# Performance work log

Hardware: AMD Instinct MI355X
Metric: run time of the kernel (lower is better)

The kernel has to match this reference:

```python
import math
import jax, jax.numpy as jnp
from jax import lax
import numpy as np

D_MODEL = 1024
BATCH = 2
SEQ = 8192
DEPTH = 2

GRID_W = 64
CTX_LEN = 256
NORM_EPS = 1e-6

ATT_HEADS = 8
ATT_KV_HEADS = 2
HEAD_DIM = 64
ATT_WIDTH = ATT_HEADS * HEAD_DIM
KV_WIDTH = ATT_KV_HEADS * HEAD_DIM
ROPE_THETA = 10000.0
ROPE_FREQS = HEAD_DIM // 4
Q_BLOCK = 128

CONV_WIDTH = 512

POOL_WIDTH = 512
POOL_WINDOWS = (2, 4, 8, 16)
POOL_GROUP = POOL_WIDTH // 4

SSD_HEADS = 8
SSD_HEAD_DIM = 64
SSD_WIDTH = SSD_HEADS * SSD_HEAD_DIM
SSD_GROUPS = 2
SSD_STATE = 64
SSD_CHUNK = 128
SSD_CONV_CH = SSD_WIDTH + 2 * SSD_GROUPS * SSD_STATE
DT_MIN = 1e-3
DT_MAX = 1e-1

N_BRANCH = 4
BRANCH_WIDTH = 512

D_FF = 2816

IN_SPLITS = (ATT_WIDTH, KV_WIDTH, KV_WIDTH,
             CONV_WIDTH, CONV_WIDTH, CONV_WIDTH,
             POOL_WIDTH,
             SSD_WIDTH, SSD_CONV_CH, 2 * SSD_HEADS,
             N_BRANCH * D_MODEL)
IN_DIM = 768 + 1536 + 512 + 512 + 768 + 16 + 4096


F32 = jnp.float32


def rms_norm(x, g):
    xf = x.astype(F32)
    y = xf * lax.rsqrt(jnp.mean(xf * xf, axis=-1, keepdims=True) + NORM_EPS)
    return (y * g.astype(F32)).astype(x.dtype)


def modulation(cond, w_mod, b_mod):
    m = jax.nn.silu(cond) @ w_mod + b_mod
    return jnp.split(m[..., None, :], 6, axis=-1)


def modulate(h, shift, scale):
    return h * (1 + scale) + shift


def conv3_centred(u, w):
    up = jnp.pad(u, ((0, 0), (1, 1), (0, 0)))
    return up[:, :-2] * w[0] + up[:, 1:-1] * w[1] + up[:, 2:] * w[2]


def split_in(proj):
    idx = [int(i) for i in np.cumsum(IN_SPLITS)[:-1]]
    return jnp.split(proj, idx, axis=-1)


def axial_rope_tables(n_tokens):
    rows = n_tokens // GRID_W
    row = jnp.repeat(jnp.arange(rows), GRID_W).astype(F32)
    col = jnp.tile(jnp.arange(GRID_W), rows).astype(F32)
    inv = ROPE_THETA ** (-jnp.arange(ROPE_FREQS, dtype=F32) / ROPE_FREQS)
    ang = jnp.stack([row[:, None] * inv, col[:, None] * inv], axis=1)
    return jnp.cos(ang), jnp.sin(ang)


def apply_axial_rope(t, cos, sin):
    b, n, h, d = t.shape
    tf = t.astype(F32).reshape(b, n, h, 2, 2, ROPE_FREQS)
    t1, t2 = tf[..., 0, :], tf[..., 1, :]
    cs, sn = cos[None, :, None], sin[None, :, None]
    out = jnp.stack([t1 * cs - t2 * sn, t1 * sn + t2 * cs], axis=-2)
    return out.reshape(b, n, h, d).astype(t.dtype)


def split_heads(t, n_heads):
    return t.reshape(t.shape[0], t.shape[1], n_heads, HEAD_DIM)


def gqa_attend(q, k, v):
    b, nq, h, dh = q.shape
    g = k.shape[2]
    qg = q.reshape(b, nq, g, h // g, dh)
    s = jnp.einsum('bqgrd,bkgd->bgrqk', qg, k).astype(F32) * (dh ** -0.5)
    p = jax.nn.softmax(s, axis=-1).astype(v.dtype)
    o = jnp.einsum('bgrqk,bkgd->bqgrd', p, v)
    return o.reshape(b, nq, h, dh)


def attention_branch(q, k, v, qc, kc, vc, q_norm, k_norm, with_ctx_out):
    b, n, _ = q.shape
    cos, sin = axial_rope_tables(n)
    q = apply_axial_rope(rms_norm(split_heads(q, ATT_HEADS), q_norm), cos, sin)
    k = apply_axial_rope(rms_norm(split_heads(k, ATT_KV_HEADS), k_norm), cos, sin)
    v = split_heads(v, ATT_KV_HEADS)
    kc = rms_norm(split_heads(kc, ATT_KV_HEADS), k_norm)
    vc = split_heads(vc, ATT_KV_HEADS)
    keys = jnp.concatenate([kc, k], axis=1)
    vals = jnp.concatenate([vc, v], axis=1)
    qb = q.reshape(b, n // Q_BLOCK, Q_BLOCK, ATT_HEADS, HEAD_DIM).transpose(1, 0, 2, 3, 4)
    out = lax.map(lambda blk: gqa_attend(blk, keys, vals), qb)
    out = out.transpose(1, 0, 2, 3, 4).reshape(b, n, ATT_WIDTH)
    out_c = None
    if with_ctx_out:
        qch = rms_norm(split_heads(qc, ATT_HEADS), q_norm)
        out_c = gqa_attend(qch, kc, vc).reshape(b, qc.shape[1], ATT_WIDTH)
    return out, out_c


def short_conv_branch(b_gate, c_gate, u, w_conv):
    return b_gate * conv3_centred(c_gate * u, w_conv)


def centred_pool_minus_self(u, window):
    n = u.shape[1]
    uf = u.astype(F32)
    cs = jnp.pad(jnp.cumsum(uf, axis=1), ((0, 0), (1, 0), (0, 0)))
    t = jnp.arange(n)
    lo = jnp.clip(t - window // 2, 0, n)
    hi = jnp.clip(t + window // 2, 0, n)
    mean = (cs[:, hi] - cs[:, lo]) / (hi - lo).astype(F32)[None, :, None]
    return (mean - uf).astype(u.dtype)


def pool_branch(u, w_pool, pool_scale):
    b, n, _ = u.shape
    groups = jnp.split(u, len(POOL_WINDOWS), axis=-1)
    pooled = jnp.stack([centred_pool_minus_self(g, w) for g, w in zip(groups, POOL_WINDOWS)], axis=-2)
    mixed = jnp.einsum('blgc,gcd->blgd', pooled, w_pool).reshape(b, n, POOL_WIDTH)
    return mixed * pool_scale


def segsum(a):
    t = a.shape[-1]
    rep = jnp.broadcast_to(a[..., :, None], a.shape + (t,))
    rep = jnp.where(jnp.tril(jnp.ones((t, t), bool), -1), rep, 0.0)
    s = jnp.cumsum(rep, axis=-2)
    return jnp.where(jnp.tril(jnp.ones((t, t), bool), 0), s, -jnp.inf)


def ssd_scan(x, dt, a_rate, bm, cm, h0):
    b, l, nh, p = x.shape
    g, n = bm.shape[2], bm.shape[3]
    r = nh // g
    nc, tt = l // SSD_CHUNK, SSD_CHUNK
    xdt = (x.astype(F32) * dt[..., None]).reshape(b, nc, tt, g, r, p)
    bc = bm.astype(F32).reshape(b, nc, tt, g, n)
    cc = cm.astype(F32).reshape(b, nc, tt, g, n)
    a = (dt * a_rate).reshape(b, nc, tt, g, r).transpose(0, 1, 3, 4, 2)
    a_cum = jnp.cumsum(a, axis=-1)
    cb = jnp.einsum('bclgn,bcsgn->bcgls', cc, bc)
    w = cb[:, :, :, None] * jnp.exp(segsum(a))
    y_diag = jnp.einsum('bcgrls,bcsgrp->bclgrp', w, xdt)
    decay_to_end = jnp.exp(a_cum[..., -1:] - a_cum)
    states = jnp.einsum('bcsgn,bcgrs,bcsgrp->bcgrpn', bc, decay_to_end, xdt)
    chunk_decay = jnp.exp(a_cum[..., -1])

    def step(h, inp):
        st, dec = inp
        return h * dec[..., None, None] + st, h

    h_final, h_prev = lax.scan(step, h0.reshape(b, g, r, p, n),
                               (jnp.moveaxis(states, 1, 0), jnp.moveaxis(chunk_decay, 1, 0)))
    h_prev = jnp.moveaxis(h_prev, 0, 1)
    y_off = jnp.einsum('bclgn,bcgrpn,bcgrl->bclgrp', cc, h_prev, jnp.exp(a_cum))
    y = (y_diag + y_off).reshape(b, l, nh, p)
    return y.astype(x.dtype), h_final.reshape(b, nh, p, n)


def ssd_prep(xbc, dt_raw, conv_w, conv_b, dt_bias):
    b, l, _ = xbc.shape
    xbc = jax.nn.silu(conv3_centred(xbc, conv_w) + conv_b)
    xs, bm, cm = jnp.split(xbc, [SSD_WIDTH, SSD_WIDTH + SSD_GROUPS * SSD_STATE], axis=-1)
    xs = xs.reshape(b, l, SSD_HEADS, SSD_HEAD_DIM)
    bm = bm.reshape(b, l, SSD_GROUPS, SSD_STATE)
    cm = cm.reshape(b, l, SSD_GROUPS, SSD_STATE)
    dt = jax.nn.softplus(dt_raw.astype(F32).reshape(b, l, 2, SSD_HEADS) + dt_bias.astype(F32))
    return xs, bm, cm, dt


def ssd_branch(z, xbc, dt_raw, zc, xbcc, dtc_raw, conv_w, conv_b, dt_bias, a_log, d_skip, norm_g,
               with_ctx_out):
    xs, bm, cm, dt = ssd_prep(xbc, dt_raw, conv_w, conv_b, dt_bias)
    xs_c, bm_c, cm_c, dt_c = ssd_prep(xbcc, dtc_raw, conv_w, conv_b, dt_bias)
    a_rate = -jnp.exp(a_log.astype(F32))
    b = xs.shape[0]
    y = d_skip[:, None] * xs
    y_c = d_skip[:, None] * xs_c
    for d, flip in enumerate((False, True)):
        f = (lambda t: jnp.flip(t, axis=1)) if flip else (lambda t: t)
        h0 = jnp.zeros((b, SSD_HEADS, SSD_HEAD_DIM, SSD_STATE), F32)
        yd_c, h_ctx = ssd_scan(f(xs_c), f(dt_c[:, :, d]), a_rate[d], f(bm_c), f(cm_c), h0)
        yd, _ = ssd_scan(f(xs), f(dt[:, :, d]), a_rate[d], f(bm), f(cm), h_ctx)
        y = y + f(yd)
        y_c = y_c + f(yd_c)
    out = rms_norm(y.reshape(z.shape) * jax.nn.silu(z), norm_g)
    out_c = rms_norm(y_c.reshape(zc.shape) * jax.nn.silu(zc), norm_g) if with_ctx_out else None
    return out, out_c


def merge_branches(branches, gate_logits, w_branch):
    b, n, _ = gate_logits.shape
    gates = jax.nn.sigmoid(gate_logits.astype(F32)).astype(gate_logits.dtype).reshape(b, n, N_BRANCH, D_MODEL)
    proj = jnp.einsum('blkc,kcd->blkd', jnp.stack(branches, axis=-2), w_branch)
    return jnp.sum(gates * proj, axis=-2)


def mixing_sublayer(h, hc, w_in, q_norm, k_norm, conv_short, pool_w, pool_scale,
                    ssd_conv_w, ssd_conv_b, ssd_dt_bias, ssd_a_log, ssd_d, ssd_norm,
                    w_branch, w_out, with_ctx_out):
    q, k, v, bg, cg, u, pu, z, xbc, dt, gl = split_in(h @ w_in)
    qc, kc, vc, bgc, cgc, uc, puc, zc, xbcc, dtc, glc = split_in(hc @ w_in)
    att, att_c = attention_branch(q, k, v, qc, kc, vc, q_norm, k_norm, with_ctx_out)
    ssd, ssd_c = ssd_branch(z, xbc, dt, zc, xbcc, dtc, ssd_conv_w, ssd_conv_b, ssd_dt_bias,
                            ssd_a_log, ssd_d, ssd_norm, with_ctx_out)
    y = merge_branches((att, short_conv_branch(bg, cg, u, conv_short),
                        pool_branch(pu, pool_w, pool_scale), ssd), gl, w_branch) @ w_out
    if not with_ctx_out:
        return y, None
    yc = merge_branches((att_c, short_conv_branch(bgc, cgc, uc, conv_short),
                         pool_branch(puc, pool_w, pool_scale), ssd_c), glc, w_branch) @ w_out
    return y, yc


def conv_ffn(h, w_up, w_conv, w_down):
    up = conv3_centred(h @ w_up, w_conv)
    g, v = jnp.split(up, 2, axis=-1)
    return (jax.nn.silu(g) * v) @ w_down


def setup_inputs(seed: int = 0) -> dict:
    key = jax.random.key(seed)
    ks = iter(jax.random.split(key, 40))

    def nrm(shape, scale):
        return jax.random.normal(next(ks), shape, F32) * scale

    def gain(shape):
        return 1.0 + 0.02 * jax.random.normal(next(ks), shape, F32)

    u = jax.random.uniform(next(ks), (DEPTH, 2, SSD_HEADS), F32)
    dt0 = jnp.exp(u * (math.log(DT_MAX) - math.log(DT_MIN)) + math.log(DT_MIN))
    ssd_dt_bias = dt0 + jnp.log(-jnp.expm1(-dt0))
    ssd_a_log = jnp.log(jax.random.uniform(next(ks), (DEPTH, 2, SSD_HEADS), F32, 1.0, 16.0))
    return {
        "x": nrm((BATCH, SEQ, D_MODEL), 1.0),
        "c": nrm((BATCH, D_MODEL), 1.0),
        "ctx": nrm((BATCH, CTX_LEN, D_MODEL), 1.0),
        "c_ctx": nrm((D_MODEL,), 1.0),
        "w_mod": nrm((DEPTH, D_MODEL, 6 * D_MODEL), 0.5 * D_MODEL ** -0.5),
        "b_mod": nrm((DEPTH, 6 * D_MODEL), 0.02),
        "norm_mix": gain((DEPTH, D_MODEL)),
        "w_in": nrm((DEPTH, D_MODEL, IN_DIM), D_MODEL ** -0.5),
# ... rest of the reference not shown
```

## Files before the change

kernel.hip:

```cpp
#include <hip/hip_runtime.h>
#include <hip/hip_cooperative_groups.h>
#include <stdint.h>
#include <stdio.h>
namespace cg = cooperative_groups;

typedef unsigned short u16;
typedef __attribute__((ext_vector_type(8))) short bf16x8;
typedef __attribute__((ext_vector_type(16))) float f32x16;
typedef __bf16 bf16x2_t __attribute__((ext_vector_type(2)));
typedef float f2_t __attribute__((ext_vector_type(2)));

#define DEV __device__ __forceinline__

constexpr int R = 16896;
constexpr int RB = 8448;
constexpr int PW = 4096;
constexpr int C_Q = 0, C_K = 512, C_BG = 768, C_CG = 1280, C_U = 1792, C_PU = 2304, C_Z = 2816, C_XS = 3328, C_BM = 3840, C_CM = 3968;
constexpr int C_YM = 1280;
constexpr int NTHR = 256;
constexpr int SMEM_BYTES = 77824;

constexpr size_t OFF_WT_IN = 0;
constexpr size_t OFF_WT_BR = OFF_WT_IN + (size_t)8208 * 1024 * 2;
constexpr size_t OFF_WT_OUT = OFF_WT_BR + (size_t)4 * 1024 * 512 * 2;
// ... 39 lines not shown
  f[0] = bflo(u.x); f[1] = bfhi(u.x); f[2] = bflo(u.y); f[3] = bfhi(u.y);
  f[4] = bflo(u.z); f[5] = bfhi(u.z); f[6] = bflo(u.w); f[7] = bfhi(u.w);
}
DEV uint4 pack8(const float* f) {
  uint4 u; u.x = pack2(f[0], f[1]); u.y = pack2(f[2], f[3]); u.z = pack2(f[4], f[5]); u.w = pack2(f[6], f[7]);
  return u;
}
DEV bf16x8 as_bf16x8(uint4 u) { union { uint4 a; bf16x8 b; } x; x.a = u; return x.b; }
DEV f32x16 mfma32(bf16x8 a, bf16x8 b, f32x16 c) { return __builtin_amdgcn_mfma_f32_32x32x16_bf16(a, b, c, 0, 0, 0); }
DEV int rowmap(int reg, int h) { return (reg & 3) + 8 * (reg >> 2) + 4 * h; }

DEV const float* xin_row(const Params& p, int r) {
  int b = r / RB, rr = r - b * RB;
  return rr < 256 ? p.ctx + ((size_t)(b * 256 + rr)) * 1024 : p.x + ((size_t)(b * 8192 + rr - 256)) * 1024;
}
DEV float* xres_row(const Params& p, int r) {
  int b = r / RB, rr = r - b * RB;
  return rr < 256 ? (float*)(p.ws + OFF_XC) + ((size_t)(b * 256 + rr)) * 1024 : p.out + ((size_t)(b * 8192 + rr - 256)) * 1024;
}
DEV int cond_of_row(int r) { int b = r / RB; return (r - b * RB) < 256 ? 2 : b; }

DEV bool tile_map(int j, int x, int Mt, int Nt, int& mt, int& nt) {
  int Mx = (Mt - x + 7) >> 3;
  int total = Mx * Nt;
  if (j >= total) return false;
  int full = Nt >> 3, per_full = Mx * 8;
  int mi, n;
  if (j < full * per_full) { int c = j / per_full; int rem = j - c * per_full; mi = rem >> 3; n = c * 8 + (rem & 7); }
  else { int rem = j - full * per_full; int wl = Nt - full * 8; mi = rem / wl; n = full * 8 + (rem - mi * wl); }
  mt = x + 8 * mi; nt = n;
  return true;
}

#define LAS3 __attribute__((address_space(3)))
template <int MI, int NI>
DEV void gemm_core(const u16* __restrict__ A, int lda, int arow0, int amax, const u16* __restrict__ Bt, int ldb, int brow0,
                   int brow1, int K, f32x16 (&acc)[MI][NI], char* smem) {
  const int t = tid(), lane = t & 63, w = t >> 6, wr = w >> 1, wc = w & 1, r = lane & 31, h = lane >> 5;
  constexpr int ASB = 4096 * MI, STB = 4096 * (MI + NI);
  const int lrow = lane >> 2, lp = lane & 3;
  unsigned oa[MI], ob[NI];
#pragma unroll
  for (int i = 0; i < MI; ++i) {
    int R_ = (w * MI + i) * 16 + lrow;
    int ar_ = arow0 + R_; ar_ = ar_ < 0 ? 0 : (ar_ > amax ? amax : ar_);
    oa[i] = (unsigned)ar_ * (unsigned)lda + (unsigned)((lp ^ ((R_ >> 2) & 3)) * 8);
  }
#pragma unroll
  for (int i = 0; i < NI; ++i) {
    int R_ = (w * NI + i) * 16 + lrow;
    int br_ = R_ < 64 ? brow0 + R_ : brow1 + R_ - 64;
    ob[i] = (unsigned)br_ * (unsigned)ldb + (unsigned)((lp ^ ((R_ >> 2) & 3)) * 8);
  }
  const int wu = __builtin_amdgcn_readfirstlane(w);
  char* sA_w = smem + wu * (1024 * MI);
  char* sB_w = smem + ASB + wu * (1024 * NI);
#pragma unroll
  for (int i = 0; i < MI; ++i) oa[i] *= 2u;
#pragma unroll
  for (int i = 0; i < NI; ++i) ob[i] *= 2u;
#define GLDS(stg, k0)                                                                                                    \
  {                                                                                                                      \
    char* da_ = sA_w + (stg) * STB;                                                                                      \
    char* db_ = sB_w + (stg) * STB;                                                                                      \
    const char* ga_ = (const char*)(A + (k0));                                                                           \
    const char* gb_ = (const char*)(Bt + (k0));                                                                          \
    _Pragma("unroll") for (int i = 0; i < MI; ++i)                                                                       \
        __builtin_amdgcn_global_load_lds((const void*)(ga_ + oa[i]), (LAS3 void*)(da_ + i * 1024), 16, 0, 0);            \
    _Pragma("unroll") for (int i = 0; i < NI; ++i)                                                                       \
        __builtin_amdgcn_global_load_lds((const void*)(gb_ + ob[i]), (LAS3 void*)(db_ + i * 1024), 16, 0, 0);            \
  }
  const int sw = (r >> 2) & 3;
  const int co0 = ((0 + h) ^ sw) << 4, co1 = ((2 + h) ^ sw) << 4;
  const int arow_b = (wr * 32 * MI + r) * 64;
  const int brow_b = ASB + (wc * 32 * NI + r) * 64;
  const int nk = K >> 5;
  GLDS(0, 0);
  GLDS(1, 32);
  int st = 0;
  for (int kt = 0; kt < nk; ++kt) {
    if (kt + 1 < nk) {
      if (MI + NI == 6) asm volatile("s_waitcnt vmcnt(6)" ::: "memory");
      else if (MI + NI == 4) asm volatile("s_waitcnt vmcnt(4)" ::: "memory");
      else asm volatile("s_waitcnt vmcnt(3)" ::: "memory");
    } else {
      asm volatile("s_waitcnt vmcnt(0)" ::: "memory");
    }
    __builtin_amdgcn_s_barrier();
    asm volatile("" ::: "memory");
    if (kt + 2 < nk) {
      int s2 = st + 2; s2 = s2 >= 3 ? s2 - 3 : s2;
      GLDS(s2, (kt + 2) << 5);
    }
    const char* cur = smem + st * STB;
#pragma unroll
    for (int ks = 0; ks < 2; ++ks) {
      const int co = ks == 0 ? co0 : co1;
      bf16x8 fb[NI];
#pragma unroll
      for (int ni = 0; ni < NI; ++ni) fb[ni] = *(const bf16x8*)(cur + brow_b + ni * 2048 + co);
#pragma unroll
      for (int mi = 0; mi < MI; ++mi) {
        bf16x8 fa = *(const bf16x8*)(cur + arow_b + mi * 2048 + co);
#pragma unroll
        for (int ni = 0; ni < NI; ++ni) acc[mi][ni] = mfma32(fa, fb[ni], acc[mi][ni]);
      }
    }
    st = st == 2 ? 0 : st + 1;
  }
  __syncthreads();
#undef GLDS
}

template <int MI, int NI>
DEV void zero_accm(f32x16 (&acc)[MI][NI]) {
#pragma unroll
  for (int a = 0; a < MI; ++a)
#pragma unroll
    for (int b = 0; b < NI; ++b)
#pragma unroll
      for (int i = 0; i < 16; ++i) acc[a][b][i] = 0.f;
}
template <int NI>
DEV void zero_acc(f32x16 (&acc)[2][NI]) { zero_accm<2, NI>(acc); }

DEV void mod_item(const Params& p, int item, char* smem) {
  int layer = item / 192, cgp = item - layer * 192;
  int t = tid(), kq = t >> 3, cq = t & 7;
  float* ssil = (float*)smem;
  float* red = ssil + 3 * 1024;
#pragma unroll
  for (int i = t; i < 3072; i += NTHR) {
    int a = i >> 10, k = i & 1023;
    float cv = a == 0 ? p.c[k] : (a == 1 ? p.c[1024 + k] : p.c_ctx[k]);
    ssil[i] = silu_f(cv);
  }
  __syncthreads();
  int col = cgp * 32 + cq * 4;
  const float* W = p.w_mod + (size_t)layer * 1024 * 6144 + col;
  float acc[3][4];
#pragma unroll
  for (int a = 0; a < 3; ++a)
#pragma unroll
    for (int b = 0; b < 4; ++b) acc[a][b] = 0.f;
#pragma unroll 1
  for (int k0 = kq * 32; k0 < kq * 32 + 32; k0 += 8) {
    float4 wv[8];
#pragma unroll
    for (int j = 0; j < 8; ++j) wv[j] = *(const float4*)(W + (size_t)(k0 + j) * 6144);
#pragma unroll
    for (int j = 0; j < 8; ++j) {
#pragma unroll
      for (int a = 0; a < 3; ++a) {
        float sv = ssil[a * 1024 + k0 + j];
        acc[a][0] += sv * wv[j].x; acc[a][1] += sv * wv[j].y; acc[a][2] += sv * wv[j].z; acc[a][3] += sv * wv[j].w;
      }
    }
  }
#pragma unroll
  for (int a = 0; a < 3; ++a)
#pragma unroll
    for (int b = 0; b < 4; ++b) red[(kq * 3 + a) * 32 + cq * 4 + b] = acc[a][b];
  __syncthreads();
  if (t < 96) {
    int a = t >> 5, cc = t & 31;
    float sum = 0.f;
// ... 570 lines not shown
#pragma unroll
    for (int pt = 0; pt < 2; ++pt) {
      f32x16 T;
#pragma unroll
      for (int i = 0; i < 16; ++i) T[i] = 0.f;
#pragma unroll
      for (int kk = 0; kk < 4; ++kk) {
        bf16x8 af = *(const bf16x8*)(sH + (pt * 32 + r) * 72 + kk * 16 + h * 8);
        T = mfma32(af, cf[kk], T);
      }
#pragma unroll
      for (int i = 0; i < 16; ++i) Y[pt][i] += T[i] * e;
    }
  }
#pragma unroll
  for (int d = 0; d < 2; ++d) {
    const float A_l = d == 0 ? Af_l : Ab_l;
    const float* sAd = sA + d * 128;
    const float* sDd = sD + d * 128;
#pragma unroll
    for (int st = 0; st < 4; ++st) {
      if (d == 0 ? (st > w) : (st < w)) continue;
      float wv[16];
#pragma unroll
      for (int reg = 0; reg < 16; ++reg) {
        int s = st * 32 + rowmap(reg, h);
        bool ok = d == 0 ? (s <= l) : (s >= l);
        float e = ok ? __expf(A_l - sAd[s]) * sDd[s] : 0.f;
        wv[reg] = X[st][reg] * e;
      }
#pragma unroll
      for (int sp = 0; sp < 2; ++sp) {
        bf16x8 bfrag = as_bf16x8(pack8(wv + sp * 8));
#pragma unroll
        for (int pt = 0; pt < 2; ++pt) {
          const u16* base = sXT + (pt * 32 + r) * ST + st * 32 + sp * 16 + 4 * h;
          uint2 lo = *(const uint2*)base, hi = *(const uint2*)(base + 8);
          uint4 ua; ua.x = lo.x; ua.y = lo.y; ua.z = hi.x; ua.w = hi.y;
          Y[pt] = mfma32(as_bf16x8(ua), bfrag, Y[pt]);
        }
      }
    }
  }
  u16* P = (u16*)(p.ws + OFF_P);
  const float dsk = p.ssd_d[layer * 8 + head];
  const int row = r0 + l;
  float ssq = 0.f;
  uint2 zpre[2][4];
#pragma unroll
  for (int pt = 0; pt < 2; ++pt)
#pragma unroll
    for (int q = 0; q < 4; ++q) zpre[pt][q] = *(const uint2*)(P + (size_t)row * PW + C_Z + head * 64 + pt * 32 + 8 * q + 4 * h);
#pragma unroll
  for (int pt = 0; pt < 2; ++pt)
#pragma unroll
    for (int q = 0; q < 4; ++q) {
      int p0 = pt * 32 + 8 * q + 4 * h;
      u16* zp = P + (size_t)row * PW + C_Z + head * 64 + p0;
      uint2 uz = zpre[pt][q];
      float z[4] = {bflo(uz.x), bfhi(uz.x), bflo(uz.y), bfhi(uz.y)};
      float gv[4];
#pragma unroll
      for (int i = 0; i < 4; ++i) {
        float xs = bf2f(sXT[(p0 + i) * ST + l]);
        float y = Y[pt][4 * q + i] + dsk * xs;
        gv[i] = y * silu_f(z[i]);
        ssq += gv[i] * gv[i];
      }
      uint2 uo; uo.x = pack2(gv[0], gv[1]); uo.y = pack2(gv[2], gv[3]);
      *(uint2*)zp = uo;
    }
  ssq += __shfl_xor(ssq, 32);
  if (h == 0) ((float*)(p.ws + OFF_SSQ))[(size_t)row * 8 + head] = ssq;
  __syncthreads();
}

DEV void attn_item(const Params& p, int b, int head, int qrow0, int nkeys, u16* outp, int ostride, char* smem) {
  u16* P = (u16*)(p.ws + OFF_P);
  const u16* VT = (const u16*)(p.ws + OFF_VT);
  const int t = tid(), lane = t & 63, w = t >> 6, r = lane & 31, h = lane >> 5;
  const int g = head >> 2;
  const u16* Kb = P + (size_t)(b * RB) * PW + C_K + g * 64;
  const u16* Vb = VT + (size_t)((b * 2 + g) * 64) * RB;
  bf16x8 qf[2][4];
#pragma unroll
  for (int qs = 0; qs < 2; ++qs)
#pragma unroll
    for (int kk = 0; kk < 4; ++kk)
      qf[qs][kk] = *(const bf16x8*)(P + (size_t)(qrow0 + w * 64 + qs * 32 + r) * PW + C_Q + head * 64 + kk * 16 + h * 8);
  f32x16 o[2][2];
  zero_acc<2>(o);
  float m[2] = {0.f, 0.f}, lsum[2] = {0.f, 0.f};
  u16* sbuf = (u16*)smem;
  const int c8 = (t & 7) * 8, ro = t >> 3;
  const u16* kp0 = Kb + (size_t)ro * PW + c8;
  const u16* vp0 = Vb + (size_t)ro * RB + c8;
  uint4 rk0 = *(const uint4*)(kp0), rk1 = *(const uint4*)(kp0 + (size_t)32 * PW);
  uint4 rv0 = *(const uint4*)(vp0), rv1 = *(const uint4*)(vp0 + (size_t)32 * RB);
  const int sofs = ro * 72 + c8;
  *(uint4*)(sbuf + sofs) = rk0;
  *(uint4*)(sbuf + sofs + 32 * 72) = rk1;
  *(uint4*)(sbuf + 64 * 72 + sofs) = rv0;
  *(uint4*)(sbuf + 64 * 72 + sofs + 32 * 72) = rv1;
  __syncthreads();
  const int ntile = nkeys >> 6;
  for (int kt = 0; kt < ntile; ++kt) {
    const bool more = kt + 1 < ntile;
    if (more) {
      int k0 = (kt + 1) << 6;
      rk0 = *(const uint4*)(kp0 + (size_t)k0 * PW);
      rk1 = *(const uint4*)(kp0 + (size_t)(k0 + 32) * PW);
      rv0 = *(const uint4*)(vp0 + k0);
      rv1 = *(const uint4*)(vp0 + (size_t)32 * RB + k0);
    }
    const u16* sK = sbuf + (kt & 1) * (128 * 72);
    const u16* sV = sK + 64 * 72;
    f32x16 s[2][2];
    const bool anym = __builtin_amdgcn_ballot_w64(m[0] != 0.f || m[1] != 0.f) != 0ull;
    if (anym) {
#pragma unroll
      for (int ks = 0; ks < 2; ++ks)
#pragma unroll
        for (int qs = 0; qs < 2; ++qs)
#pragma unroll
          for (int i = 0; i < 16; ++i) s[ks][qs][i] = -m[qs];
#pragma unroll
      for (int ks = 0; ks < 2; ++ks)
#pragma unroll
        for (int kk = 0; kk < 4; ++kk) {
          bf16x8 a = *(const bf16x8*)(sK + (ks * 32 + r) * 72 + kk * 16 + h * 8);
          const bf16x8 q0 = qf[0][kk], q1 = qf[1][kk];
          s[ks][0] = mfma32(a, q0, s[ks][0]);
          s[ks][1] = mfma32(a, q1, s[ks][1]);
        }
    } else {
      const f32x16 zero16 = {0.f, 0.f, 0.f, 0.f, 0.f, 0.f, 0.f, 0.f, 0.f, 0.f, 0.f, 0.f, 0.f, 0.f, 0.f, 0.f};
#pragma unroll
      for (int ks = 0; ks < 2; ++ks)
#pragma unroll
        for (int kk = 0; kk < 4; ++kk) {
          bf16x8 a = *(const bf16x8*)(sK + (ks * 32 + r) * 72 + kk * 16 + h * 8);
          const bf16x8 q0 = qf[0][kk], q1 = qf[1][kk];
          s[ks][0] = mfma32(a, q0, kk == 0 ? zero16 : s[ks][0]);
          s[ks][1] = mfma32(a, q1, kk == 0 ? zero16 : s[ks][1]);
        }
    }
    uint4 pf[2][2][2];
#pragma unroll
    for (int qs = 0; qs < 2; ++qs) {
      float rs = 0.f;
#pragma unroll
      for (int ks = 0; ks < 2; ++ks) {
        float pv[16];
#pragma unroll
        for (int i = 0; i < 16; ++i) { pv[i] = __builtin_amdgcn_exp2f(s[ks][qs][i]); rs += pv[i]; }
        pf[ks][0][qs] = pack8(pv);
        pf[ks][1][qs] = pack8(pv + 8);
      }
      if (__builtin_amdgcn_ballot_w64(!(rs < 1.0e9f)) != 0ull) {
        float mx = s[0][qs][0];
#pragma unroll
        for (int i = 1; i < 16; ++i) mx = fmaxf(mx, s[0][qs][i]);
#pragma unroll
        for (int i = 0; i < 16; ++i) mx = fmaxf(mx, s[1][qs][i]);
        mx = fmaxf(mx, __shfl_xor(mx, 32));
        const float d = fmaxf(mx - 8.f, 0.f);
        const float alpha = __builtin_amdgcn_exp2f(-d);
        m[qs] += d;
        lsum[qs] *= alpha;
#pragma unroll
        for (int i = 0; i < 16; ++i) { o[0][qs][i] *= alpha; o[1][qs][i] *= alpha; }
        rs = 0.f;
#pragma unroll
        for (int ks = 0; ks < 2; ++ks) {
          float pv[16];
#pragma unroll
          for (int i = 0; i < 16; ++i) { pv[i] = __builtin_amdgcn_exp2f(s[ks][qs][i] - d); rs += pv[i]; }
          pf[ks][0][qs] = pack8(pv);
          pf[ks][1][qs] = pack8(pv + 8);
        }
      }
      lsum[qs] += rs;
    }
#pragma unroll
    for (int ds = 0; ds < 2; ++ds)
#pragma unroll
      for (int ks = 0; ks < 2; ++ks)
#pragma unroll
        for (int sp = 0; sp < 2; ++sp) {
          bf16x8 a = *(const bf16x8*)(sV + (ds * 32 + r) * 72 + ks * 32 + sp * 16 + 8 * h);
          o[ds][0] = mfma32(a, as_bf16x8(pf[ks][sp][0]), o[ds][0]);
          o[ds][1] = mfma32(a, as_bf16x8(pf[ks][sp][1]), o[ds][1]);
        }
    if (more) {
      u16* nxt = sbuf + ((kt + 1) & 1) * (128 * 72);
      *(uint4*)(nxt + sofs) = rk0;
      *(uint4*)(nxt + sofs + 32 * 72) = rk1;
      *(uint4*)(nxt + 64 * 72 + sofs) = rv0;
      *(uint4*)(nxt + 64 * 72 + sofs + 32 * 72) = rv1;
    }
    __syncthreads();
  }
#pragma unroll
  for (int qs = 0; qs < 2; ++qs) {
    float lt = lsum[qs] + __shfl_xor(lsum[qs], 32);
    float inv = 1.f / lt;
    int row = qrow0 + w * 64 + qs * 32 + r;
#pragma unroll
    for (int ds = 0; ds < 2; ++ds)
#pragma unroll
      for (int q = 0; q < 4; ++q) {
        int d0 = ds * 32 + 8 * q + 4 * h;
        uint2 u; u.x = pack2(o[ds][qs][4 * q] * inv, o[ds][qs][4 * q + 1] * inv);
        u.y = pack2(o[ds][qs][4 * q + 2] * inv, o[ds][qs][4 * q + 3] * inv);
        *(uint2*)(outp + (size_t)row * ostride + head * 64 + d0) = u;
      }
  }
}

template <int NI>
DEV void merge_phase(const Params& p, int mode, char* smem) {
  const bool lat_only = mode == 1;
  u16* P = (u16*)(p.ws + OFF_P);
  const u16* H = (const u16*)(p.ws + OFF_H);
  const u16* WTI = (const u16*)(p.ws + OFF_WT_IN);
  const u16* WTB = (const u16*)(p.ws + OFF_WT_BR);
  const u16* PO = (const u16*)(p.ws + OFF_POOLED);
  const float* SSQ = (const float*)(p.ws + OFF_SSQ);
  const int x = bid() & 7, lb = bid() >> 3, nl = gridDim.x >> 3;
  int mt, nt;
  for (int j = lb;; j += nl) {
    if (mode == 3) {
      int tile = bid() + (j - lb) / nl * (int)gridDim.x;
      if (tile >= 4 * (16 / NI)) break;
      mt = 128 + tile / (16 / NI); nt = tile % (16 / NI);
    } else if (!tile_map(j, x, 128, 16 / NI, mt, nt)) break;
    const int t = tid(), lane = t & 63, w = t >> 6, wr = w >> 1, wc = w & 1, r = lane & 31, h = lane >> 5;
    const int m0 = lat_only ? (mt >> 6) * RB + 256 + (mt & 63) * 128 : mt * 128, n0 = nt * (64 * NI);
    f32x16 tot[2][NI];
    zero_accm<2, NI>(tot);
#pragma unroll 1
    for (int k = 0; k < 4; ++k) {
      unsigned gp[2][NI][8];
      {
        f32x16 gacc[2][NI];
        zero_accm<2, NI>(gacc);
        int br = 4112 + k * 1024 + n0;
        gemm_core<2, NI>(H, 1024, m0, R - 1, WTI, 1024, br, br + 64, 1024, gacc, smem);
#pragma unroll
        for (int a = 0; a < 2; ++a)
#pragma unroll
          for (int bq = 0; bq < NI; ++bq)
#pragma unroll
            for (int i = 0; i < 8; ++i) gp[a][bq][i] = pack2(sigmoid_f(gacc[a][bq][2 * i]), sigmoid_f(gacc[a][bq][2 * i + 1]));
      }
      f32x16 pacc[2][NI];
      zero_accm<2, NI>(pacc);
      const u16* A; int lda;
      if (k == 0) { A = P + C_Q; lda = PW; }
      else if (k == 1) { A = P + C_BG; lda = PW; }
      else if (k == 2) { A = PO; lda = 512; }
      else { A = P + C_Z; lda = PW; }
      gemm_core<2, NI>(A, lda, m0, R - 1, WTB + (size_t)k * 1024 * 512, 512, n0, n0 + 64, 512, pacc, smem);
      if (k == 3) {
        const float* sb = SSQ + (size_t)m0 * 8;
#pragma unroll
        for (int mi = 0; mi < 2; ++mi)
#pragma unroll
          for (int reg = 0; reg < 16; ++reg) {
            unsigned off = (unsigned)(wr * 64 + 4 * h + mi * 32 + (reg & 3) + 8 * (reg >> 2)) * 8;
            const float4* sp = (const float4*)(sb + off);
            float4 s0 = sp[0], s1 = sp[1];
            float ss = s0.x + s0.y + s0.z + s0.w + s1.x + s1.y + s1.z + s1.w;
            float rstd = rsqrtf(ss * (1.f / 512.f) + 1e-6f);
#pragma unroll
            for (int bq = 0; bq < NI; ++bq) pacc[mi][bq][reg] *= rstd;
          }
      }
#pragma unroll
      for (int a = 0; a < 2; ++a)
#pragma unroll
        for (int bq = 0; bq < NI; ++bq)
#pragma unroll
          for (int i = 0; i < 8; ++i) {
            tot[a][bq][2 * i] += bflo(gp[a][bq][i]) * pacc[a][bq][2 * i];
            tot[a][bq][2 * i + 1] += bfhi(gp[a][bq][i]) * pacc[a][bq][2 * i + 1];
          }
    }
    u16* tb = P + (size_t)m0 * PW + C_YM + n0 + wc * (32 * NI);
#pragma unroll
    for (int mi = 0; mi < 2; ++mi)
#pragma unroll
      for (int reg = 0; reg < 16; ++reg) {
        unsigned off = (unsigned)(wr * 64 + 4 * h + mi * 32 + (reg & 3) + 8 * (reg >> 2)) * PW + r;
#pragma unroll
        for (int bq = 0; bq < NI; ++bq) tb[off + bq * 32] = f2bf(tot[mi][bq][reg]);
      }
  }
}

template <int MI>
DEV void resid_gemm_phase(const Params& p, int layer, int which, bool from_input, char* smem) {
  const u16* P = (const u16*)(p.ws + OFF_P);
  const float* mod = (const float*)(p.ws + OFF_MOD);
  const int x = bid() & 7, lb = bid() >> 3, nl = gridDim.x >> 3;
  int mt, nt;
  for (int j = lb; tile_map(j, x, MI == 4 ? 64 : 128, 8, mt, nt); j += nl) {
    const int t = tid(), lane = t & 63, w = t >> 6, wr = w >> 1, wc = w & 1, r = lane & 31, h = lane >> 5;
    const int m0 = MI == 4 ? (mt >> 5) * RB + 256 + (mt & 31) * 256 : mt * 128, n0 = nt * 128;
    f32x16 acc[MI][2];
    zero_accm<MI, 2>(acc);
    if (which == 0) gemm_core<MI, 2>(P + C_YM, PW, m0, R - 1, (const u16*)(p.ws + OFF_WT_OUT), 1024, n0, n0 + 64, 1024, acc, smem);
    else gemm_core<MI, 2>(P, 2816, m0, R - 1, (const u16*)(p.ws + OFF_WT_DOWN), 2816, n0, n0 + 64, 2816, acc, smem);
    const int cond = cond_of_row(m0);
    const float* gate = mod + (size_t)(layer * 3 + cond) * 6144 + (which == 0 ? 2048 : 5120) + n0 + wc * 64;
    const float* sb = (from_input ? xin_row(p, m0) : xres_row(p, m0)) + n0 + wc * 64;
    float* db = xres_row(p, m0) + n0 + wc * 64;
    const float gv0 = gate[r], gv1 = gate[32 + r];
#pragma unroll
    for (int mi = 0; mi < MI; ++mi) {
      float x0[16], x1[16];
      const float* sbm = sb + (size_t)(wr * (32 * MI) + 4 * h + mi * 32) * 1024 + r;
      float* dbm = db + (size_t)(wr * (32 * MI) + 4 * h + mi * 32) * 1024 + r;
#pragma unroll
      for (int reg = 0; reg < 16; ++reg) {
        unsigned off = (unsigned)((reg & 3) + 8 * (reg >> 2)) * 1024;
        x0[reg] = sbm[off]; x1[reg] = sbm[off + 32];
      }
      __builtin_amdgcn_sched_barrier(0);
#pragma unroll
      for (int reg = 0; reg < 16; ++reg) {
        unsigned off = (unsigned)((reg & 3) + 8 * (reg >> 2)) * 1024;
        dbm[off] = x0[reg] + gv0 * acc[mi][0][reg];
        dbm[off + 32] = x1[reg] + gv1 * acc[mi][1][reg];
      }
      __builtin_amdgcn_sched_barrier(0);
    }
  }
  if (MI == 2) {
    const int S = which == 0 ? 16 : 11, Ksub = which == 0 ? 64 : 256;
    for (int li = bid(); li < 32 * S; li += gridDim.x) {
      const int t = tid(), lane = t & 63, w = t >> 6, wr = w >> 1, wc = w & 1, r = lane & 31, h = lane >> 5;
      const int tile = li / S, ks = li - tile * S;
      const int m0 = (128 + (tile >> 3)) * 128, n0 = (tile & 7) * 128, koff = ks * Ksub;
      f32x16 acc[2][2];
      zero_accm<2, 2>(acc);
      if (which == 0) gemm_core<2, 2>(P + C_YM + koff, PW, m0, R - 1, (const u16*)(p.ws + OFF_WT_OUT) + koff, 1024, n0, n0 + 64, Ksub, acc, smem);
      else gemm_core<2, 2>(P + koff, 2816, m0, R - 1, (const u16*)(p.ws + OFF_WT_DOWN) + koff, 2816, n0, n0 + 64, Ksub, acc, smem);
      const float* gate = mod + (size_t)(layer * 3 + 1) * 6144 + (which == 0 ? 2048 : 5120) + n0 + wc * 64;
      float* db = xres_row(p, m0) + n0 + wc * 64;
      const float gv0 = gate[r], gv1 = gate[32 + r];
#pragma unroll
      for (int mi = 0; mi < 2; ++mi)
#pragma unroll
        for (int reg = 0; reg < 16; ++reg) {
          unsigned off = (unsigned)(wr * 64 + 4 * h + mi * 32 + (reg & 3) + 8 * (reg >> 2)) * 1024 + r;
          atomicAdd(db + off, gv0 * acc[mi][0][reg]);
          atomicAdd(db + off + 32, gv1 * acc[mi][1][reg]);
          if ((reg & 3) == 3) __builtin_amdgcn_sched_barrier(0);
        }
    }
  }
}

DEV void ffn_up_phase(const Params& p, int layer, char* smem) {
  constexpr int MI = 4, TR = 64 * MI, SS = 136;
  u16* ACT = (u16*)(p.ws + OFF_P);
  const u16* H = (const u16*)(p.ws + OFF_H);
  const u16* WT = (const u16*)(p.ws + OFF_WT_UP);
  const float* fc = p.ffn_conv + (size_t)layer * 3 * 5632;
  u16* stg = (u16*)smem;
  const int x = bid() & 7, lb = bid() >> 3, nl = gridDim.x >> 3;
  int mt, nt;
  for (int j = lb; tile_map(j, x, 67, 44, mt, nt); j += nl) {
    const int t = tid(), lane = t & 63, w = t >> 6, wr = w >> 1, wc = w & 1, r = lane & 31, h = lane >> 5;
    const int mrow0 = mt * (TR - 2) - 1;
    f32x16 acc[MI][2];
// ... 77 lines not shown
    unsigned nloc = b.st[0], nx = b.st[1];
    if (nloc == 0u) { xcd_barrier_complete(bar, b.x, nloc, nx); b.st[0] = nloc; b.st[1] = nx; }
    const unsigned old = xb_add(&bar[XB_XSUB(b.x)], 1u);
    const unsigned gen = old / nloc;
    if (old + 1u == (gen + 1u) * nloc) {
      __builtin_amdgcn_fence(__ATOMIC_RELEASE, "agent");
      asm volatile("s_waitcnt vmcnt(0)" ::: "memory");
      const unsigned og = xb_add(&bar[XB_TOP], 1u);
      const unsigned tg = og / nx;
      if (og + 1u == (tg + 1u) * nx) xb_add(&bar[XB_TOPGEN], 1u);
      else XB_SPIN(xb_ld(&bar[XB_TOPGEN]) == tg, bar);
      __builtin_amdgcn_fence(__ATOMIC_ACQUIRE, "agent");
      xb_add(&bar[XB_XGEN(b.x)], 1u);
      asm volatile("s_waitcnt vmcnt(0)" ::: "memory");
    } else {
      XB_SPIN(xb_ld(&bar[XB_XGEN(b.x)]) == gen, bar);
      __builtin_amdgcn_fence(__ATOMIC_ACQUIRE, "agent");
      asm volatile("s_waitcnt vmcnt(0)" ::: "memory");
    }
  }
  __syncthreads();
}

#ifndef PROBE
#define PROBE 0
#endif
DEV void run_phase(const Params& p, int ph, char* smem, bool dup) {
  if (ph == 0) {
    for (int it = bid(); it < 384; it += gridDim.x) mod_item(p, it, smem);
    {
      float* cosT = (float*)(p.ws + OFF_ROPE);
      float* sinT = cosT + 128 * 16;
      for (int i = bid() * NTHR + tid(); i < 2048; i += gridDim.x * NTHR) {
        int pos = i >> 4, f = i & 15;
        float inv = powf(10000.f, -(float)f / 16.f);
        float ang = (float)pos * inv;
        cosT[i] = cosf(ang); sinT[i] = sinf(ang);
      }
    }
    convert_weights(p, 0, 0, smem);
    return;
  }
  if (ph == 21) { norm_phase(p, 0, 2, false); return; }
  const int layer = (ph - 1) / 10, q = (ph - 1) % 10;
  switch (q) {
    case 0:
      norm_phase(p, layer, 0, layer == 0);
      break;
    case 1: inproj_phase(p, layer, smem); break;
    case 2: {
      const int n1 = 2 * 66 * 8, n2 = R / 4;
      for (int it = bid(); it < n1 + 2 * n2; it += gridDim.x) {
        if (it < n1) ssd1_item(p, layer, it, smem);
        else if (it < n1 + n2) pooled_item(p, it - n1);
        else if (!dup) sconv_item(p, layer, it - n1 - n2);
      }
    } break;
    case 3: ssd2_phase(p); if (!dup) convert_weights(p, layer, 1, smem); break;
    case 4: {
      const int na = layer == 0 ? 512 + 16 : 512, ns = 2 * 66 * 8;
#pragma unroll 1
      for (int it = bid(); it < na; it += gridDim.x) {
        int b, head, qrow0, nkeys;
        if (it < 512) {
          int xx = it & 7, jj = it >> 3;
          b = xx >> 2;
          int g = (xx >> 1) & 1, sub = (xx & 1) * 64 + jj;
          head = g * 4 + (sub >> 5);
          qrow0 = b * RB + 256 + (sub & 31) * 256; nkeys = RB;
        } else {
          int jj = it - 512;
          b = jj >> 3; head = jj & 7; qrow0 = b * RB; nkeys = 256;
        }
        if (dup) attn_item(p, b, head, qrow0, nkeys, (u16*)p.out, 512, smem);
        else attn_item(p, b, head, qrow0, nkeys, (u16*)(p.ws + OFF_P) + C_Q, PW, smem);
      }
      if (dup) break;
#pragma unroll 1
      for (int it = (bid() + gridDim.x - (na % gridDim.x)) % gridDim.x; it < ns; it += gridDim.x) {
        if (layer == 1 && ((it % (66 * 8)) >> 3) < 2) continue;
        ssd3_item(p, layer, it, smem);
      }
    } break;
    case 5: if (layer == 0) { merge_phase<2>(p, 2, smem); merge_phase<1>(p, 3, smem); } else merge_phase<2>(p, 1, smem); break;
    case 6: if (layer == 0) resid_gemm_phase<2>(p, layer, 0, true, smem); else resid_gemm_phase<4>(p, layer, 0, false, smem); break;
    case 7: norm_phase(p, layer, 1, false); if (layer == 0 && !dup) convert_weights(p, 1, 0, smem); break;
    case 8: ffn_up_phase(p, layer, smem); break;
    case 9: if (layer == 0) resid_gemm_phase<2>(p, layer, 1, false, smem); else resid_gemm_phase<4>(p, layer, 1, false, smem); break;
  }
}

__global__ void __launch_bounds__(NTHR, 2) mega(Params p) {
  __shared__ __attribute__((aligned(16))) char smem[SMEM_BYTES];
  cg::grid_group grid = cg::this_grid();
  if (p.phase_lo < 0) grid.sync();
  uint4* xbw = (uint4*)(smem + SMEM_BYTES - 16);
  if (__builtin_amdgcn_workitem_id_x() == 0) *xbw = make_uint4(0u, 0u, 0u, 0u);
  __syncthreads();
  XcdBarrier xb = xcd_barrier_post((unsigned*)(p.ws + OFF_BAR), (volatile LAS unsigned*)xbw);
  for (int ph = p.phase_lo; ph < p.phase_hi; ++ph) {
    run_phase(p, ph, smem, false);
#if PROBE
    {
      const int q = ph >= 1 && ph <= 20 ? (ph - 1) % 10 : -1, layer = (ph - 1) / 10;
      bool m = false;
      if (PROBE == 1) m = q == 1;
      if (PROBE == 2) m = q == 4 && layer == 0;
      if (PROBE == 3) m = q == 5;
      if (PROBE == 4) m = q == 8;
      if (PROBE == 5) m = q == 7;
      if (PROBE == 6) m = q == 2;
      if (PROBE == 9) m = ph == 0;
      if (PROBE == 10) m = q == 6 && layer == 0;
      if (PROBE == 7) { if (q >= 0) { xcd_barrier(xb); xcd_barrier(xb); } }
      if (m) { xcd_barrier(xb); run_phase(p, ph, smem, true); }
    }
#endif
    if (ph + 1 < p.phase_hi) xcd_barrier(xb);
  }
}

extern "C" void kernel_launch(void* const* d_in, const int* in_sizes, int n_in, void* d_out, int out_size, void* d_ws,
                              size_t ws_size, hipStream_t stream) {
  static int grid_blocks = 0;
  if (!grid_blocks) {
    int dev = 0, cus = 0, per_cu = 0;
    hipGetDevice(&dev);
    hipDeviceGetAttribute(&cus, hipDeviceAttributeMultiprocessorCount, dev);
    hipOccupancyMaxActiveBlocksPerMultiprocessor(&per_cu, mega, NTHR, 0);
    if (per_cu > 2) per_cu = 2;
    if (per_cu < 1) per_cu = 1;
    grid_blocks = cus * per_cu;
    grid_blocks -= grid_blocks % 8;
    if (ws_size < WS_NEEDED) fprintf(stderr, "workspace too small: %zu < %zu\n", ws_size, (size_t)WS_NEEDED);
  }
  Params p{};
  const float** pp = (const float**)&p;
  for (int i = 0; i < 26; ++i) pp[i] = (const float*)d_in[i];
  p.out = (float*)d_out;
  p.ws = (char*)d_ws;
  p.phase_lo = 0;
  p.phase_hi = 22;
  (void)hipMemsetAsync((char*)d_ws + OFF_BAR, 0, XCD_BAR_WORDS * 4, stream);
  void* args[] = {&p};
  hipError_t e = hipLaunchCooperativeKernel((void*)mega, dim3(grid_blocks), dim3(NTHR), args, 0, stream);
  if (e != hipSuccess) fprintf(stderr, "cooperative launch failed: %s (grid %d)\n", hipGetErrorString(e), grid_blocks);
}
```

Measured before the change: 3.330 ms.

## Stage attention Q in LDS and use smaller 64x64 tiles for merge remainder

```diff
diff --git a/kernel.hip b/kernel.hip
--- a/kernel.hip
+++ b/kernel.hip
@@ -145,6 +145,7 @@
     if (kt + 1 < nk) {
       if (MI + NI == 6) asm volatile("s_waitcnt vmcnt(6)" ::: "memory");
       else if (MI + NI == 4) asm volatile("s_waitcnt vmcnt(4)" ::: "memory");
+      else if (MI + NI == 2) asm volatile("s_waitcnt vmcnt(2)" ::: "memory");
       else asm volatile("s_waitcnt vmcnt(3)" ::: "memory");
     } else {
       asm volatile("s_waitcnt vmcnt(0)" ::: "memory");
@@ -881,12 +882,16 @@
   const int g = head >> 2;
   const u16* Kb = P + (size_t)(b * RB) * PW + C_K + g * 64;
   const u16* Vb = VT + (size_t)((b * 2 + g) * 64) * RB;
-  bf16x8 qf[2][4];
-#pragma unroll
-  for (int qs = 0; qs < 2; ++qs)
-#pragma unroll
-    for (int kk = 0; kk < 4; ++kk)
-      qf[qs][kk] = *(const bf16x8*)(P + (size_t)(qrow0 + w * 64 + qs * 32 + r) * PW + C_Q + head * 64 + kk * 16 + h * 8);
+  u16* sQ = (u16*)smem + 4 * 64 * 72 + w * 64 * 72;
+  {
+    const u16* qsrc = P + (size_t)(qrow0 + w * 64) * PW + C_Q + head * 64;
+#pragma unroll
+    for (int i = 0; i < 8; ++i) {
+      int idx = lane + 64 * i;
+      *(uint4*)(sQ + (idx >> 3) * 72 + (idx & 7) * 8) = *(const uint4*)(qsrc + (size_t)(idx >> 3) * PW + (idx & 7) * 8);
+    }
+  }
+  const u16* sQr = sQ + r * 72 + h * 8;
   f32x16 o[2][2];
   zero_acc<2>(o);
   float m[2] = {0.f, 0.f}, lsum[2] = {0.f, 0.f};
@@ -928,7 +933,8 @@
 #pragma unroll
         for (int kk = 0; kk < 4; ++kk) {
           bf16x8 a = *(const bf16x8*)(sK + (ks * 32 + r) * 72 + kk * 16 + h * 8);
-          const bf16x8 q0 = qf[0][kk], q1 = qf[1][kk];
+          bf16x8 q0 = *(const bf16x8*)(sQr + kk * 16);
+          bf16x8 q1 = *(const bf16x8*)(sQr + 32 * 72 + kk * 16);
           s[ks][0] = mfma32(a, q0, s[ks][0]);
           s[ks][1] = mfma32(a, q1, s[ks][1]);
         }
@@ -939,7 +945,8 @@
 #pragma unroll
         for (int kk = 0; kk < 4; ++kk) {
           bf16x8 a = *(const bf16x8*)(sK + (ks * 32 + r) * 72 + kk * 16 + h * 8);
-          const bf16x8 q0 = qf[0][kk], q1 = qf[1][kk];
+          bf16x8 q0 = *(const bf16x8*)(sQr + kk * 16);
+          bf16x8 q1 = *(const bf16x8*)(sQr + 32 * 72 + kk * 16);
           s[ks][0] = mfma32(a, q0, kk == 0 ? zero16 : s[ks][0]);
           s[ks][1] = mfma32(a, q1, kk == 0 ? zero16 : s[ks][1]);
         }
@@ -1017,7 +1024,7 @@
   }
 }
 
-template <int NI>
+template <int MI, int NI>
 DEV void merge_phase(const Params& p, int mode, char* smem) {
   const bool lat_only = mode == 1;
   u16* P = (u16*)(p.ws + OFF_P);
@@ -1031,43 +1038,43 @@
   for (int j = lb;; j += nl) {
     if (mode == 3) {
       int tile = bid() + (j - lb) / nl * (int)gridDim.x;
-      if (tile >= 4 * (16 / NI)) break;
-      mt = 128 + tile / (16 / NI); nt = tile % (16 / NI);
+      if (tile >= (512 / (64 * MI)) * (16 / NI)) break;
+      mt = tile / (16 / NI); nt = tile % (16 / NI);
     } else if (!tile_map(j, x, 128, 16 / NI, mt, nt)) break;
     const int t = tid(), lane = t & 63, w = t >> 6, wr = w >> 1, wc = w & 1, r = lane & 31, h = lane >> 5;
-    const int m0 = lat_only ? (mt >> 6) * RB + 256 + (mt & 63) * 128 : mt * 128, n0 = nt * (64 * NI);
-    f32x16 tot[2][NI];
-    zero_accm<2, NI>(tot);
+    const int m0 = mode == 3 ? 16384 + mt * (64 * MI) : (lat_only ? (mt >> 6) * RB + 256 + (mt & 63) * 128 : mt * 128), n0 = nt * (64 * NI);
+    f32x16 tot[MI][NI];
+    zero_accm<MI, NI>(tot);
 #pragma unroll 1
     for (int k = 0; k < 4; ++k) {
-      unsigned gp[2][NI][8];
+      unsigned gp[MI][NI][8];
       {
-        f32x16 gacc[2][NI];
-        zero_accm<2, NI>(gacc);
+        f32x16 gacc[MI][NI];
+        zero_accm<MI, NI>(gacc);
         int br = 4112 + k * 1024 + n0;
-        gemm_core<2, NI>(H, 1024, m0, R - 1, WTI, 1024, br, br + 64, 1024, gacc, smem);
-#pragma unroll
-        for (int a = 0; a < 2; ++a)
+        gemm_core<MI, NI>(H, 1024, m0, R - 1, WTI, 1024, br, br + 64, 1024, gacc, smem);
+#pragma unroll
+        for (int a = 0; a < MI; ++a)
 #pragma unroll
           for (int bq = 0; bq < NI; ++bq)
 #pragma unroll
             for (int i = 0; i < 8; ++i) gp[a][bq][i] = pack2(sigmoid_f(gacc[a][bq][2 * i]), sigmoid_f(gacc[a][bq][2 * i + 1]));
       }
-      f32x16 pacc[2][NI];
-      zero_accm<2, NI>(pacc);
+      f32x16 pacc[MI][NI];
+      zero_accm<MI, NI>(pacc);
       const u16* A; int lda;
       if (k == 0) { A = P + C_Q; lda = PW; }
       else if (k == 1) { A = P + C_BG; lda = PW; }
       else if (k == 2) { A = PO; lda = 512; }
       else { A = P + C_Z; lda = PW; }
-      gemm_core<2, NI>(A, lda, m0, R - 1, WTB + (size_t)k * 1024 * 512, 512, n0, n0 + 64, 512, pacc, smem);
+      gemm_core<MI, NI>(A, lda, m0, R - 1, WTB + (size_t)k * 1024 * 512, 512, n0, n0 + 64, 512, pacc, smem);
       if (k == 3) {
         const float* sb = SSQ + (size_t)m0 * 8;
 #pragma unroll
-        for (int mi = 0; mi < 2; ++mi)
+        for (int mi = 0; mi < MI; ++mi)
 #pragma unroll
           for (int reg = 0; reg < 16; ++reg) {
-            unsigned off = (unsigned)(wr * 64 + 4 * h + mi * 32 + (reg & 3) + 8 * (reg >> 2)) * 8;
+            unsigned off = (unsigned)(wr * (32 * MI) + 4 * h + mi * 32 + (reg & 3) + 8 * (reg >> 2)) * 8;
             const float4* sp = (const float4*)(sb + off);
             float4 s0 = sp[0], s1 = sp[1];
             float ss = s0.x + s0.y + s0.z + s0.w + s1.x + s1.y + s1.z + s1.w;
@@ -1077,7 +1084,7 @@
           }
       }
 #pragma unroll
-      for (int a = 0; a < 2; ++a)
+      for (int a = 0; a < MI; ++a)
 #pragma unroll
         for (int bq = 0; bq < NI; ++bq)
 #pragma unroll
@@ -1088,10 +1095,10 @@
     }
     u16* tb = P + (size_t)m0 * PW + C_YM + n0 + wc * (32 * NI);
 #pragma unroll
-    for (int mi = 0; mi < 2; ++mi)
+    for (int mi = 0; mi < MI; ++mi)
 #pragma unroll
       for (int reg = 0; reg < 16; ++reg) {
-        unsigned off = (unsigned)(wr * 64 + 4 * h + mi * 32 + (reg & 3) + 8 * (reg >> 2)) * PW + r;
+        unsigned off = (unsigned)(wr * (32 * MI) + 4 * h + mi * 32 + (reg & 3) + 8 * (reg >> 2)) * PW + r;
 #pragma unroll
         for (int bq = 0; bq < NI; ++bq) tb[off + bq * 32] = f2bf(tot[mi][bq][reg]);
       }
@@ -1335,7 +1342,7 @@
         ssd3_item(p, layer, it, smem);
       }
     } break;
-    case 5: if (layer == 0) { merge_phase<2>(p, 2, smem); merge_phase<1>(p, 3, smem); } else merge_phase<2>(p, 1, smem); break;
+    case 5: if (layer == 0) { merge_phase<2, 2>(p, 2, smem); merge_phase<1, 1>(p, 3, smem); } else merge_phase<2, 2>(p, 1, smem); break;
     case 6: if (layer == 0) resid_gemm_phase<2>(p, layer, 0, true, smem); else resid_gemm_phase<4>(p, layer, 0, false, smem); break;
     case 7: norm_phase(p, layer, 1, false); if (layer == 0 && !dup) convert_weights(p, 1, 0, smem); break;
     case 8: ffn_up_phase(p, layer, smem); break;
```

After: 3.322 ms (median of 2 runs). No clear change (-0.2%).
